# Optimization experiments

Hardware: AMD Instinct MI355X
Metric: run time of the kernel (lower is better)

## Reference

```python
import jax, jax.numpy as jnp
from jax import lax
import numpy as np

D_MODEL = 1024
BATCH = 8
SEQ = 2048
DEPTH = 4
DEC_BATCH = 16
DEC_SEQ = 16
PAST_LEN = 1024

CHUNK = 64
SB_HEADS = 6
SB_DIM = 64
SB_WIDTH = SB_HEADS * SB_DIM
SB_BLOCK = 128
POOL_WINDOWS = (2, 4, 8, 16)
POOL_GROUPS = 4
POOL_GDIM = 64
POOL_WIDTH = POOL_GROUPS * POOL_GDIM
POOL_HIST = max(POOL_WINDOWS) - 1
GLA_HEADS = 4
GLA_DK = 96
GLA_DV = 96
GLA_KW = GLA_HEADS * GLA_DK
GLA_VW = GLA_HEADS * GLA_DV
GLA_RANK = 16
GLA_TAU = 16.0
N_BRANCH = 3
MEM_LEN = 256
X_HEADS = 4
X_DIM = D_MODEL // X_HEADS
FF = -(-8 * D_MODEL // (3 * 256)) * 256
EPS = 1e-6
IN_SPLITS = (SB_WIDTH, SB_WIDTH, SB_WIDTH, POOL_WIDTH, GLA_KW, GLA_KW, GLA_VW, GLA_VW, GLA_RANK, D_MODEL, D_MODEL, D_MODEL)
IN_WIDTH = 3 * SB_WIDTH + POOL_WIDTH + 2 * GLA_KW + 2 * GLA_VW + GLA_RANK + N_BRANCH * D_MODEL


def rmsnorm(x, g):
    xf = x.astype(jnp.float32)
    y = xf * lax.rsqrt(jnp.mean(xf * xf, axis=-1, keepdims=True) + EPS)
    return (y * g.astype(jnp.float32)).astype(x.dtype)


def stick_breaking(q, k, v, q_pos, k_pos):
    z = jnp.einsum('bqhd,bkhd->bhqk', q, k).astype(jnp.float32) * (q.shape[-1] ** -0.5)
    mask = (k_pos[None, :] < q_pos[:, None])[None, None]
    log_beta = jax.nn.log_sigmoid(z)
    log_fail = jnp.where(mask, jax.nn.log_sigmoid(-z), 0.0)
    after = lax.cumsum(log_fail, axis=3, reverse=True) - log_fail
    w = jnp.where(mask, jnp.exp(log_beta + after), 0.0)
    return jnp.einsum('bhqk,bkhd->bqhd', w.astype(v.dtype), v)


def sb_prompt(q, k, v):
    B, T, H, D = q.shape
    nb = T // SB_BLOCK
    pos = jnp.arange(T)
    qb = q.reshape(B, nb, SB_BLOCK, H, D).swapaxes(0, 1)
    pb = pos.reshape(nb, SB_BLOCK)
    ob = lax.map(lambda a: stick_breaking(a[0], k, v, a[1], pos), (qb, pb))
    return ob.swapaxes(0, 1).reshape(B, T, H, D)


def pool_mix(u, hist, pos0):
    B, T, C = u.shape
    full = jnp.concatenate([hist.astype(u.dtype), u], axis=1)
    ff = full.astype(jnp.float32)
    cs = jnp.concatenate([jnp.zeros((B, 1, C), jnp.float32), jnp.cumsum(ff, axis=1)], axis=1)
    pos = pos0 + jnp.arange(T)
    P = POOL_HIST
    outs = []
    for g, w in enumerate(POOL_WINDOWS):
        sl = slice(g * POOL_GDIM, (g + 1) * POOL_GDIM)
        s = cs[:, P + 1:P + 1 + T, sl] - cs[:, P + 1 - w:P + 1 - w + T, sl]
        cnt = jnp.minimum(pos + 1, w).astype(jnp.float32)
        outs.append(s / cnt[None, :, None])
    pooled = jnp.concatenate(outs, axis=-1) - ff[:, P:]
    return pooled.astype(u.dtype), full[:, -POOL_HIST:]


def gla(q, k, v, log_a, S0, L):
    B, T, H, DK = q.shape
    DV = v.shape[-1]
    n = T // L

    def to_chunks(a):
        return a.reshape(B, n, L, H, a.shape[-1]).swapaxes(0, 1).astype(jnp.float32)

    causal = jnp.tril(jnp.ones((L, L), bool))[None, :, :, None, None]

    def step(S, inp):
        qc, kc, vc, ac = inp
        b = jnp.cumsum(ac, axis=1)
        o_inter = jnp.einsum('blhk,bhkv->blhv', qc * jnp.exp(b), S)
        rel = b[:, :, None] - b[:, None, :]
        decay = jnp.exp(jnp.where(causal, rel, -jnp.inf))
        att = jnp.einsum('bthk,bshk,btshk->bhts', qc, kc, decay)
        o_intra = jnp.einsum('bhts,bshv->bthv', att, vc)
        bL = b[:, -1]
        S_new = jnp.exp(bL)[..., None] * S + jnp.einsum('bshk,bshv->bhkv', kc * jnp.exp(bL[:, None] - b), vc)
        return S_new, o_inter + o_intra

    S, o = lax.scan(step, S0.astype(jnp.float32), (to_chunks(q), to_chunks(k), to_chunks(v), to_chunks(log_a)))
    return S, o.swapaxes(0, 1).reshape(B, T, H, DV)


def token_mixers(h, p, l, sb_past, pool_hist, S0, pos0, gla_chunk):
    B, T, _ = h.shape
    idx = np.cumsum(np.array(IN_SPLITS))[:-1].tolist()
    qa, ka, va, u, qc, kc, vc, gc, lr, ga, gb, gcg = jnp.split(h @ p['w_in'][l], idx, axis=-1)
    qa = qa.reshape(B, T, SB_HEADS, SB_DIM)
    ka = ka.reshape(B, T, SB_HEADS, SB_DIM)
    va = va.reshape(B, T, SB_HEADS, SB_DIM)
    if sb_past is None:
        oa = sb_prompt(qa, ka, va)
    else:
        K = jnp.concatenate([sb_past[0].astype(ka.dtype), ka], axis=1)
        V = jnp.concatenate([sb_past[1].astype(va.dtype), va], axis=1)
        oa = stick_breaking(qa, K, V, pos0 + jnp.arange(T), jnp.arange(K.shape[1]))
    oa = oa.reshape(B, T, SB_WIDTH)
    pooled, pool_new = pool_mix(u, pool_hist, pos0)
    ob = jnp.einsum('btgc,gcd->btgd', pooled.reshape(B, T, POOL_GROUPS, POOL_GDIM), p['w_pool'][l])
    ob = ob.reshape(B, T, POOL_WIDTH) * p['pool_scale'][l]
    log_a = jax.nn.log_sigmoid((lr @ p['w_gla_a2'][l] + p['b_gla_a'][l]).astype(jnp.float32)) / GLA_TAU
    S_new, oc = gla((qc * (GLA_DK ** -0.5)).reshape(B, T, GLA_HEADS, GLA_DK),
                    kc.reshape(B, T, GLA_HEADS, GLA_DK),
                    vc.reshape(B, T, GLA_HEADS, GLA_DV),
                    log_a.reshape(B, T, GLA_HEADS, GLA_DK), S0, gla_chunk)
    oc = rmsnorm(oc, p['gla_norm'][l].reshape(GLA_HEADS, GLA_DV)).reshape(B, T, GLA_VW)
    oc = (oc * jax.nn.silu(gc.astype(jnp.float32))).astype(h.dtype)
    merged = (jax.nn.sigmoid(ga) * (oa @ p['w_branch_a'][l])
              + jax.nn.sigmoid(gb) * (ob @ p['w_branch_b'][l])
              + jax.nn.sigmoid(gcg) * (oc @ p['w_branch_c'][l]))
    out = (merged @ p['w_mix_out'][l]).astype(h.dtype)
    return out, ka, va, pool_new, S_new


def mem_kv(mem, g, wk, wv):
    B, M, _ = mem.shape
    m = rmsnorm(mem, g)
    return (m @ wk).reshape(B, M, X_HEADS, X_DIM), (m @ wv).reshape(B, M, X_HEADS, X_DIM)


def cross_attn(h, mk, mv, wq, wo):
    B, T, _ = h.shape
    q = (h @ wq).reshape(B, T, X_HEADS, X_DIM)
    s = jnp.einsum('bthd,bmhd->bhtm', q, mk.astype(q.dtype)).astype(jnp.float32) * (X_DIM ** -0.5)
    pr = jax.nn.softmax(s, axis=-1).astype(h.dtype)
    o = jnp.einsum('bhtm,bmhd->bthd', pr, mv.astype(h.dtype)).reshape(B, T, D_MODEL)
    return o @ wo


def swiglu(h, w_in, w_out):
    g, u = jnp.split(h @ w_in, 2, axis=-1)
    return (jax.nn.silu(g) * u) @ w_out


def layer(x, p, l, sb_past, pool_hist, S0, mk, mv, pos0, gla_chunk):
    h = rmsnorm(x, p['norm_mix_pre'][l])
    mix, k_new, v_new, pool_new, S_new = token_mixers(h, p, l, sb_past, pool_hist, S0, pos0, gla_chunk)
    x = x + rmsnorm(mix, p['norm_mix_post'][l]).astype(x.dtype)
    h = rmsnorm(x, p['norm_x_pre'][l])
    x = x + rmsnorm(cross_attn(h, mk, mv, p['w_xq'][l], p['w_xo'][l]), p['norm_x_post'][l]).astype(x.dtype)
    h = rmsnorm(x, p['norm_ffn_pre'][l])
    x = x + rmsnorm(swiglu(h, p['w_ffn_in'][l], p['w_ffn_out'][l]), p['norm_ffn_post'][l]).astype(x.dtype)
    return x, k_new, v_new, pool_new, S_new


def setup_inputs(seed: int = 0) -> dict:
    key = jax.random.key(seed)
    ks = jax.random.split(key, 40)
    f32 = jnp.float32

    def nrm(k, shape, fan_in):
        return jax.random.normal(k, shape, f32) * (fan_in ** -0.5)

    def gain(k, shape):
        return 1.0 + 0.05 * jax.random.normal(k, shape, f32)

    L = DEPTH
    return {
        'x_prompt': jax.random.normal(ks[0], (BATCH, SEQ, D_MODEL), f32),
        'x_sample': jax.random.normal(ks[1], (DEC_BATCH, DEC_SEQ, D_MODEL), f32),
        'mem_prompt': jax.random.normal(ks[2], (BATCH, MEM_LEN, D_MODEL), f32),
        'cache_sb_k': jax.random.normal(ks[3], (L, DEC_BATCH, PAST_LEN, SB_HEADS, SB_DIM), f32),
        'cache_sb_v': jax.random.normal(ks[4], (L, DEC_BATCH, PAST_LEN, SB_HEADS, SB_DIM), f32),
        'state_pool': jax.random.normal(ks[5], (L, DEC_BATCH, POOL_HIST, POOL_WIDTH), f32),
        'state_gla': jax.random.normal(ks[6], (L, DEC_BATCH, GLA_HEADS, GLA_DK, GLA_DV), f32),
        'cache_mem_k': jax.random.normal(ks[7], (L, DEC_BATCH, MEM_LEN, X_HEADS, X_DIM), f32),
        'cache_mem_v': jax.random.normal(ks[8], (L, DEC_BATCH, MEM_LEN, X_HEADS, X_DIM), f32),
        'w_in': nrm(ks[9], (L, D_MODEL, IN_WIDTH), D_MODEL),
        'w_gla_a2': nrm(ks[10], (L, GLA_RANK, GLA_KW), GLA_RANK),
        'b_gla_a': 0.1 * jax.random.normal(ks[11], (L, GLA_KW), f32),
        'gla_norm': gain(ks[12], (L, GLA_VW)),
        'w_pool': nrm(ks[13], (L, POOL_GROUPS, POOL_GDIM, POOL_GDIM), POOL_GDIM),
        'pool_scale': 1.0 + 0.1 * jax.random.normal(ks[14], (L, POOL_WIDTH), f32),
        'w_branch_a': nrm(ks[15], (L, SB_WIDTH, D_MODEL), SB_WIDTH),
        'w_branch_b': nrm(ks[16], (L, POOL_WIDTH, D_MODEL), POOL_WIDTH),
        'w_branch_c': nrm(ks[17], (L, GLA_VW, D_MODEL), GLA_VW),
        'w_mix_out': nrm(ks[18], (L, D_MODEL, D_MODEL), D_MODEL),
        'mem_norm': gain(ks[19], (L, D_MODEL)),
        'w_xq': nrm(ks[20], (L, D_MODEL, D_MODEL), D_MODEL),
        'w_xk': nrm(ks[21], (L, D_MODEL, D_MODEL), D_MODEL),
        'w_xv': nrm(ks[22], (L, D_MODEL, D_MODEL), D_MODEL),
        'w_xo': nrm(ks[23], (L, D_MODEL, D_MODEL), D_MODEL),
        'w_ffn_in': nrm(ks[24], (L, D_MODEL, 2 * FF), D_MODEL),
        'w_ffn_out': nrm(ks[25], (L, FF, D_MODEL), FF),
        'norm_mix_pre': gain(ks[26], (L, D_MODEL)),
        'norm_mix_post': gain(ks[27], (L, D_MODEL)),
        'norm_x_pre': gain(ks[28], (L, D_MODEL)),
        'norm_x_post': gain(ks[29], (L, D_MODEL)),
        'norm_ffn_pre': gain(ks[30], (L, D_MODEL)),
        'norm_ffn_post': gain(ks[31], (L, D_MODEL)),
    }


def reference(x_prompt, x_sample, mem_prompt, cache_sb_k, cache_sb_v, state_pool, state_gla,
              cache_mem_k, cache_mem_v, w_in, w_gla_a2, b_gla_a, gla_norm, w_pool, pool_scale,
              w_branch_a, w_branch_b, w_branch_c, w_mix_out, mem_norm, w_xq, w_xk, w_xv, w_xo,
              w_ffn_in, w_ffn_out, norm_mix_pre, norm_mix_post, norm_x_pre, norm_x_post,
              norm_ffn_pre, norm_ffn_post):
    p = dict(w_in=w_in, w_gla_a2=w_gla_a2, b_gla_a=b_gla_a, gla_norm=gla_norm, w_pool=w_pool,
             pool_scale=pool_scale, w_branch_a=w_branch_a, w_branch_b=w_branch_b,
             w_branch_c=w_branch_c, w_mix_out=w_mix_out, w_xq=w_xq, w_xo=w_xo,
             w_ffn_in=w_ffn_in, w_ffn_out=w_ffn_out, norm_mix_pre=norm_mix_pre,
             norm_mix_post=norm_mix_post, norm_x_pre=norm_x_pre, norm_x_post=norm_x_post,
             norm_ffn_pre=norm_ffn_pre, norm_ffn_post=norm_ffn_post)
    B = x_prompt.shape[0]
    Ts = x_sample.shape[1]
    yp, ys = x_prompt, x_sample
    kp, vp, poolp, glap, mkp, mvp = [], [], [], [], [], []
    kss, vss, pools, glas = [], [], [], []
    pool_zero = jnp.zeros((B, POOL_HIST, POOL_WIDTH), x_prompt.dtype)
# ... rest of the reference not shown
```

## Files before the change

kernel.hip:

```cpp
#include <hip/hip_runtime.h>
#include <hip/hip_cooperative_groups.h>
#include <cstdio>
#include <cstdint>
namespace cg = cooperative_groups;

namespace pg8 {
#define PG8_LAS __attribute__((address_space(3)))
typedef unsigned short bf16_t;
typedef short bf16x8 __attribute__((ext_vector_type(8)));
typedef float f32x4 __attribute__((ext_vector_type(4)));
typedef unsigned u32x4 __attribute__((ext_vector_type(4)));
typedef unsigned u32x2 __attribute__((ext_vector_type(2)));
constexpr int BM = 256, BK = 64, HALF = 128, HTB = HALF * BK * 2  , STAGE_BYTES = 8 * HTB, NXCD = 8, WGM = 8;

__host__ __device__ __forceinline__ int lds_byte(int r, int c) { const int st = (r >> 4) * 2 + (c >> 5), rr = r & 15, cc = c & 31, ob = rr * 64 + cc * 2; return st * 1024 + (ob ^ (((ob >> 9) & 1) << 5)); }
__host__ __device__ __forceinline__ void stage_rc(int b, int& R, int& C) { const int st = b / 1024, sb = b % 1024, swz = sb ^ (((sb >> 9) & 1) << 5); R = (st >> 1) * 16 + swz / 64; C = (st & 1) * 32 + (swz % 64) / 2; }
__host__ __device__ __forceinline__ int perm32(int rho) { const int n = rho >> 4, i = rho & 15; return 8 * (i >> 2) + 4 * n + (i & 3); }

struct Unit { int pm, pn; const char* a; const char* b; };
struct Gemm { int K, lda, ldb; };

struct TileOrder {
    int nM, nN, G, c, lda, ldb; const char* A; const char* B;
    __device__ void init(const void* A_, int lda_, const void* B_, int ldb_, int, int nM_, int nN_, int G_, int c_) {
// ... 550 lines not shown
        *(LAS u32x4*)(KS + lane * 72 + 8 * wv) = kr;
#pragma unroll
        for (int i = 0; i < 4; ++i) { const unsigned w = vr[i]; VT[(8 * wv + 2 * i) * 72 + lane] = (unsigned short)(w & 0xffffu); VT[(8 * wv + 2 * i + 1) * 72 + lane] = (unsigned short)(w >> 16); }
        __syncthreads();
        if (jt > 0) { kr = *(const u32x4*)(kbase + (size_t)(64 * (jt - 1) + lane) * NINP); vr = *(const u32x4*)(vbase + (size_t)(64 * (jt - 1) + lane) * NINP); }
        if (64 * jt < q0 + 31) {
            f32x16 z[2];
#pragma unroll
            for (int kb = 0; kb < 2; ++kb) {
                f32x16 acc;
#pragma unroll
                for (int i = 0; i < 16; ++i) acc[i] = 0.f;
#pragma unroll
                for (int kk = 0; kk < 4; ++kk) { const bf16x8 a = *(const LAS bf16x8*)(KS + (32 * kb + c) * 72 + 16 * kk + 8 * hi); acc = MFMA32(a, qf[kk], acc); }
                z[kb] = acc;
            }
            f32x16 e[2]; float T[8];
            const int sbase = 64 * jt + 4 * hi;
#pragma unroll
            for (int kb = 0; kb < 2; ++kb)
#pragma unroll
                for (int g = 0; g < 4; ++g) {
                    float lf[4];
#pragma unroll
                    for (int j = 0; j < 4; ++j) {
                        const int r = 4 * g + j; const float zz = z[kb][r] * 0.125f; const bool valid = (sbase + 32 * kb + 8 * g + j) < tq;
                        const float sp = softplusf_(zz); lf[j] = valid ? -sp : 0.f; z[kb][r] = valid ? zz - sp : -1.0e30f;
                    }
                    e[kb][4 * g + 3] = 0.f; e[kb][4 * g + 2] = lf[3]; e[kb][4 * g + 1] = lf[3] + lf[2]; e[kb][4 * g + 0] = lf[3] + lf[2] + lf[1];
                    T[kb * 4 + g] = e[kb][4 * g + 0] + lf[0];
                }
            float Tp[8], X[8];
#pragma unroll
            for (int gi = 0; gi < 8; ++gi) Tp[gi] = __shfl_xor(T[gi], 32);
            X[7] = 0.f;
#pragma unroll
            for (int gi = 6; gi >= 0; --gi) X[gi] = X[gi + 1] + (T[gi + 1] + Tp[gi + 1]);
            const float total = X[0] + (T[0] + Tp[0]);
#pragma unroll
            for (int kb = 0; kb < 2; ++kb)
#pragma unroll
                for (int g = 0; g < 4; ++g) {
                    const int gi = kb * 4 + g; const float off = R + X[gi] + (hi == 0 ? Tp[gi] : 0.f);
#pragma unroll
                    for (int j = 0; j < 4; ++j) { const int r = 4 * g + j; z[kb][r] = __expf(z[kb][r] + off + e[kb][r]); }
                }
            R += total;
#pragma unroll
            for (int kb = 0; kb < 2; ++kb)
#pragma unroll
                for (int s2 = 0; s2 < 2; ++s2) {
                    u32x4 pw; pw.x = pk2(z[kb][8 * s2 + 0], z[kb][8 * s2 + 1]); pw.y = pk2(z[kb][8 * s2 + 2], z[kb][8 * s2 + 3]); pw.z = pk2(z[kb][8 * s2 + 4], z[kb][8 * s2 + 5]); pw.w = pk2(z[kb][8 * s2 + 6], z[kb][8 * s2 + 7]);
                    const bf16x8 pb = __builtin_bit_cast(bf16x8, pw);
                    const int ko = 32 * kb + 16 * s2 + 4 * hi;
                    { const s16x4 lo = *(const LAS s16x4*)(VT + c * 72 + ko), hh = *(const LAS s16x4*)(VT + c * 72 + ko + 8);
                      const bf16x8 va = __builtin_shufflevector(lo, hh, 0, 1, 2, 3, 4, 5, 6, 7); o0 = MFMA32(va, pb, o0); }
                    { const s16x4 lo = *(const LAS s16x4*)(VT + (c + 32) * 72 + ko), hh = *(const LAS s16x4*)(VT + (c + 32) * 72 + ko + 8);
                      const bf16x8 va = __builtin_shufflevector(lo, hh, 0, 1, 2, 3, 4, 5, 6, 7); o1 = MFMA32(va, pb, o1); }
                }
        }
    }
    bf16_t* op = (bf16_t*)(p.ws + WS_OA) + (rowbase + tq) * 384 + h * 64 + 4 * hi;
#pragma unroll
    for (int g = 0; g < 4; ++g) {
        u32x2 w; w.x = pk2(o0[4 * g], o0[4 * g + 1]); w.y = pk2(o0[4 * g + 2], o0[4 * g + 3]); *(u32x2*)(op + 8 * g) = w;
        w.x = pk2(o1[4 * g], o1[4 * g + 1]); w.y = pk2(o1[4 * g + 2], o1[4 * g + 3]); *(u32x2*)(op + 32 + 8 * g) = w;
    }
}

DI void sb_sample_unit(const Ctx& p, int l, int b, int h, LAS unsigned char* lds) {
    const bf16_t* proj = (const bf16_t*)(p.ws + WS_PROJ);
    LAS float* qs = (LAS float*)lds;
    LAS float* Z = qs + 1024;
    LAS float* RED = Z + 16 * 1056;
    const int tid = pg8::tid_(), lane = tid & 63, wv = tid >> 6;
    const size_t srow = (size_t)MP + b * 16;
    for (int i = tid; i < 1024; i += NTHR) qs[i] = bf2f(proj[(srow + (i >> 6)) * NINP + C_QA + h * 64 + (i & 63)]) * 0.125f;
    __syncthreads();
    {
        float a0[16], a1[16];
#pragma unroll
        for (int i = 0; i < 16; ++i) { a0[i] = 0.f; a1[i] = 0.f; }
        const float* k0p = p.in[I_CSK] + ((((size_t)l * DB + b) * PAST + tid) * 6 + h) * 64; const float* k1p = k0p + (size_t)512 * 6 * 64;
        for (int d4 = 0; d4 < 16; ++d4) {
            const f32x4 ka = *(const f32x4*)(k0p + 4 * d4), kb = *(const f32x4*)(k1p + 4 * d4);
#pragma unroll
            for (int i = 0; i < 16; ++i) { const f32x4 q = *(const LAS f32x4*)(qs + i * 64 + 4 * d4);
                a0[i] += (q[0] * ka[0] + q[1] * ka[1]) + (q[2] * ka[2] + q[3] * ka[3]); a1[i] += (q[0] * kb[0] + q[1] * kb[1]) + (q[2] * kb[2] + q[3] * kb[3]); }
        }
#pragma unroll
        for (int i = 0; i < 16; ++i) { Z[i * 1056 + tid] = a0[i]; Z[i * 1056 + tid + 512] = a1[i]; }
        if (tid < 256) {
            const int i = tid >> 4, j = tid & 15; const bf16_t* kp = proj + (srow + j) * NINP + C_KA + h * 64; float s = 0.f;
            for (int d = 0; d < 64; ++d) s += qs[i * 64 + d] * bf2f(kp[d]);
            Z[i * 1056 + 1024 + j] = s;
        }
    }
    __syncthreads();
    for (int qq = 0; qq < 2; ++qq) {
        const int i = 2 * wv + qq, lim = PAST + i; LAS float* zr = Z + i * 1056;
        const int st = 17 * lane, en = (st + 17 < 1040) ? st + 17 : 1040;
        float tot = 0.f;
        for (int s = st; s < en; ++s) if (s < lim) tot -= softplusf_(zr[s]);
        float incl = tot;
#pragma unroll
        for (int o = 1; o < 64; o <<= 1) { const float t = __shfl_down(incl, o); if (lane + o < 64) incl += t; }
        float run = incl - tot;
        for (int s = en - 1; s >= st; --s) {
            const float zz = zr[s]; float w = 0.f;
            if (s < lim) { const float sp = softplusf_(zz); w = __expf(zz - sp + run); run -= sp; }
            zr[s] = w;
        }
    }
    __syncthreads();
    {
        const int d = tid & 63, g = tid >> 6;
        float o[16];
#pragma unroll
        for (int i = 0; i < 16; ++i) o[i] = 0.f;
        const float* vp = p.in[I_CSV] + (((size_t)l * DB + b) * PAST * 6 + h) * 64 + d;
        for (int s = 130 * g; s < 130 * g + 130; ++s) {
            const float v = s < PAST ? vp[(size_t)s * 384] : bf2f(proj[(srow + (s - PAST)) * NINP + C_VA + h * 64 + d]);
#pragma unroll
            for (int i = 0; i < 16; ++i) o[i] += Z[i * 1056 + s] * v;
        }
#pragma unroll
        for (int i = 0; i < 16; ++i) RED[(g * 16 + i) * 64 + d] = o[i];
    }
    __syncthreads();
    for (int i = tid; i < 1024; i += NTHR) {
        const int qi = i >> 6, d = i & 63; float s = 0.f;
#pragma unroll
        for (int g = 0; g < 8; ++g) s += RED[(g * 16 + qi) * 64 + d];
        ((bf16_t*)(p.ws + WS_OA))[(srow + qi) * 384 + h * 64 + d] = f2bf(s);
    }
}

DI void pool_unit(const Ctx& p, int l, int unit) {
    const bf16_t* proj = (const bf16_t*)(p.ws + WS_PROJ); bf16_t* pooled = (bf16_t*)(p.ws + WS_POOLED);
    const int tid = pg8::tid_(), ch = tid & 255, w = 2 << (ch >> 6);
    for (int i = 0; i < 32; ++i) {
        const int row = unit * 64 + (tid >> 8) + 2 * i;
        float s = 0.f, cnt, u0;
        if (row < MP) {
            const int t = row & (SEQ - 1); const int n = (t + 1 < w) ? t + 1 : w; cnt = (float)n;
            const bf16_t* up = proj + (size_t)row * NINP + C_U + ch; u0 = bf2f(up[0]);
            for (int j = 0; j < n; ++j) s += bf2f(*(up - (size_t)j * NINP));
            if (t >= SEQ - 15) p.out[O_POOLP + ((size_t)(l * NB + (row >> 11)) * 15 + (t - (SEQ - 15))) * 256 + ch] = u0;
        } else {
            const int rs = row - MP, b = rs >> 4, t = rs & 15; cnt = (float)w;
            const bf16_t* up = proj + (size_t)row * NINP + C_U + ch; u0 = bf2f(up[0]);
            const float* hist = p.in[I_SPOOL] + ((size_t)(l * DB + b) * 15) * 256 + ch;
            for (int j = 0; j < w; ++j) { const int tt = t - j; s += tt >= 0 ? bf2f(*(up - (size_t)j * NINP)) : hist[(15 + tt) * 256]; }
            if (t >= 1) p.out[O_POOLS + ((size_t)(l * DB + b) * 15 + (t - 1)) * 256 + ch] = u0;
        }
        pooled[(size_t)row * 256 + ch] = f2bf(s / cnt - u0);
    }
}


DI void kvout_unit(const Ctx& p, int l, int unit) {
    const bf16_t* proj = (const bf16_t*)(p.ws + WS_PROJ);
    for (int i = pg8::tid_(); i < 64 * 96; i += NTHR) {
        const int r = i / 96, ch = i % 96, row = unit * 64 + r;
        const u32x4 w = *(const u32x4*)(proj + (size_t)row * NINP + C_KA + 8 * ch);
        const bool isv = ch >= 48; const int c = 8 * (isv ? ch - 48 : ch);
        float* dst = (row < MP) ? p.out + (isv ? O_VP : O_KP) + ((size_t)l * MP + row) * 384 + c : p.out + (isv ? O_VS : O_KS) + ((size_t)l * MS + (row - MP)) * 384 + c;
        *(f32x4*)dst = (f32x4){bflo(w.x), bfhi(w.x), bflo(w.y), bfhi(w.y)}; *(f32x4*)(dst + 4) = (f32x4){bflo(w.z), bfhi(w.z), bflo(w.w), bfhi(w.w)};
    }
}
DI void memout_unit(const Ctx& p, int unit) {
    const bf16_t* mkv = (const bf16_t*)(p.ws + WS_MKV);
    for (int i = pg8::tid_(); i < 16 * 256; i += NTHR) {
        const int r = i >> 8, ch = i & 255, row = unit * 16 + r, col = 8 * ch;
        const u32x4 w = *(const u32x4*)(mkv + (size_t)row * 2048 + col);
        float* dst = p.out + (col >= 1024 ? O_MVP : O_MKP) + (size_t)row * D + (col & 1023);
        *(f32x4*)dst = (f32x4){bflo(w.x), bfhi(w.x), bflo(w.y), bfhi(w.y)}; *(f32x4*)(dst + 4) = (f32x4){bflo(w.z), bfhi(w.z), bflo(w.w), bfhi(w.w)};
    }
}
DI void memvt_unit(const Ctx& p, int unit) {
    const int l = unit >> 7, nb = (unit >> 3) & 15, b = unit & 7, tid = pg8::tid_(), n = nb * 64 + (tid & 63), wv = tid >> 6;
    const bf16_t* src = (const bf16_t*)(p.ws + WS_MKV) + ((size_t)l * 2048 + b * 256) * 2048 + 1024 + n;
    bf16_t* dst = (bf16_t*)(p.ws + WS_MEMVT) + ((size_t)l * 1024 + n) * 2048 + b * 256;
    for (int c = wv; c < 32; c += 8) {
        unsigned v[8];
#pragma unroll
        for (int j = 0; j < 8; ++j) v[j] = src[(size_t)(8 * c + j) * 2048];
        u32x4 w; w.x = v[0] | (v[1] << 16); w.y = v[2] | (v[3] << 16); w.z = v[4] | (v[5] << 16); w.w = v[6] | (v[7] << 16);
        *(u32x4*)(dst + 8 * c) = w;
    }
}

DI void gla_decay(const Ctx& p, int l, int h, size_t row0, int ntok, LAS unsigned char* lds) {
    const bf16_t* proj = (const bf16_t*)(p.ws + WS_PROJ);
    LAS float* Bc = (LAS float*)lds; LAS float* LR = (LAS float*)(lds + 24576); LAS float* A2 = (LAS float*)(lds + 28672); LAS float* BIA = (LAS float*)(lds + 34816); LAS float* SEG = (LAS float*)(lds + 35200);
    const int tid = pg8::tid_();
    for (int i = tid; i < 64 * 16; i += NTHR) { const int t = i >> 4, r = i & 15; LR[i] = t < ntok ? bf2f(proj[(row0 + t) * NINP + C_LR + r]) : 0.f; }
    for (int i = tid; i < 16 * 96; i += NTHR) { const int r = i / 96, k = i % 96; A2[i] = p.in[I_WA2][((size_t)l * 16 + r) * 384 + h * 96 + k]; }
    if (tid < 96) BIA[tid] = p.in[I_BA][l * 384 + h * 96 + tid];
    __syncthreads();
    for (int i = tid; i < 64 * 96; i += NTHR) {
        const int t = i / 96, k = i % 96; float s = BIA[k];
#pragma unroll
        for (int r = 0; r < 16; ++r) s += LR[t * 16 + r] * A2[r * 96 + k];
        Bc[i] = t < ntok ? -softplusf_(-s) * (1.f / 16.f) : 0.f;
    }
    __syncthreads();
// ... 33 lines not shown
}
DI void gla_scan(const Ctx& p, int l) {
    const int gt = blockIdx.x * NTHR + pg8::tid_(), NT = gridDim.x * NTHR;
    const float* KV = (const float*)(p.ws + WS_GKV); const float* DEC = (const float*)(p.ws + WS_GDEC); float* SP = (float*)(p.ws + WS_GSP);
    for (int e = gt; e < 32 * GK * GK; e += NT) {
        const int bh = e / (GK * GK), kv = e % (GK * GK), k = kv / GK; float S = 0.f;
#pragma unroll 4
        for (int c = 0; c < 32; ++c) { const size_t gu = (size_t)bh * 32 + c; SP[gu * (GK * GK) + kv] = S; S = DEC[gu * 96 + k] * S + KV[gu * (GK * GK) + kv]; }
        p.out[O_GLAP + ((size_t)l * 32 + bh) * (GK * GK) + kv] = S;
    }
    for (int e = gt; e < 64 * GK * GK; e += NT) {
        const int bh = e / (GK * GK), kv = e % (GK * GK), k = kv / GK; const size_t gu = (size_t)NGU_P + bh;
        const float S0 = p.in[I_SGLA][((size_t)l * 64 + bh) * (GK * GK) + kv];
        p.out[O_GLAS + ((size_t)l * 64 + bh) * (GK * GK) + kv] = DEC[gu * 96 + k] * S0 + KV[gu * (GK * GK) + kv];
    }
}
DI void gla_stage3_unit(const Ctx& p, int l, int gu, LAS unsigned char* lds) {
    const bf16_t* proj = (const bf16_t*)(p.ws + WS_PROJ);
    size_t row0; int ntok, bh, h; gla_unit_rows(gu, row0, ntok, bh, h);
    gla_decay(p, l, h, row0, ntok, lds);
    LAS float* Bc = (LAS float*)lds;
    LAS unsigned short* QP = (LAS unsigned short*)(lds + 36864);
    LAS unsigned short* KP = QP + 64 * 104;
    LAS unsigned short* VT = KP + 64 * 104;
    LAS unsigned short* ST = VT + 96 * 72;
    LAS unsigned short* ATT = ST + 96 * 104;
    const int tid = pg8::tid_(), lane = tid & 63, wv = tid >> 6, fr = lane & 15, fq = lane >> 4;
    const float* Sprev = gu < NGU_P ? (const float*)(p.ws + WS_GSP) + (size_t)gu * (GK * GK) : p.in[I_SGLA] + ((size_t)l * 64 + bh) * (GK * GK);
    for (int i = tid; i < 64 * 96; i += NTHR) {
        const int t = i / 96, k = i % 96; float qv = 0.f, kv = 0.f, vv = 0.f;
        if (t < ntok) { const bf16_t* rp = proj + (row0 + t) * NINP + h * 96 + k; const float bb = Bc[i];
            qv = bf2f(rp[C_QC]) * 0.10206207261596575f * __expf(bb); kv = bf2f(rp[C_KC]) * __expf(-bb); vv = bf2f(rp[C_VC]); }
        QP[t * 104 + k] = f2bf(qv); KP[t * 104 + k] = f2bf(kv); VT[k * 72 + t] = f2bf(vv);
    }
    for (int i = tid; i < 96 * 96; i += NTHR) { const int k = i / 96, v = i % 96; ST[v * 104 + k] = f2bf(Sprev[i]); }
    __syncthreads();
    for (int tile = 2 * wv; tile < 2 * wv + 2; ++tile) {
        const int ti = tile >> 2, si = tile & 3; f32x4 acc = {0.f, 0.f, 0.f, 0.f};
        if (si <= ti) {
#pragma unroll
            for (int ks = 0; ks < 3; ++ks) { const bf16x8 a = *(const LAS bf16x8*)(QP + (16 * ti + fr) * 104 + 32 * ks + 8 * fq), bb = *(const LAS bf16x8*)(KP + (16 * si + fr) * 104 + 32 * ks + 8 * fq); acc = MFMA16(a, bb, acc); }
        }
#pragma unroll
        for (int j = 0; j < 4; ++j) { const int t = 16 * ti + 4 * fq + j, s = 16 * si + fr; ATT[t * 72 + s] = f2bf(s <= t ? acc[j] : 0.f); }
    }
    __syncthreads();
    LAS float* OT = Bc;
    for (int tile = wv; tile < 24; tile += 8) {
        const int ti = tile / 6, vi = tile % 6; f32x4 acc = {0.f, 0.f, 0.f, 0.f};
#pragma unroll
        for (int ks = 0; ks < 2; ++ks) { const bf16x8 a = *(const LAS bf16x8*)(ATT + (16 * ti + fr) * 72 + 32 * ks + 8 * fq), bb = *(const LAS bf16x8*)(VT + (16 * vi + fr) * 72 + 32 * ks + 8 * fq); acc = MFMA16(a, bb, acc); }
#pragma unroll
        for (int ks = 0; ks < 3; ++ks) { const bf16x8 a = *(const LAS bf16x8*)(QP + (16 * ti + fr) * 104 + 32 * ks + 8 * fq), bb = *(const LAS bf16x8*)(ST + (16 * vi + fr) * 104 + 32 * ks + 8 * fq); acc = MFMA16(a, bb, acc); }
#pragma unroll
        for (int j = 0; j < 4; ++j) OT[(16 * ti + 4 * fq + j) * 96 + 16 * vi + fr] = acc[j];
    }
    __syncthreads();
    bf16_t* oc = (bf16_t*)(p.ws + WS_OC);
    for (int tt = 0; tt < 8; ++tt) {
        const int t = wv * 8 + tt; if (t >= ntok) break;
        const float a0 = OT[t * 96 + lane], a1 = lane < 32 ? OT[t * 96 + 64 + lane] : 0.f;
        const float rs = rsqrtf(wave_sum(a0 * a0 + a1 * a1) * (1.f / 96.f) + EPS);
        const bf16_t* gp = proj + (row0 + t) * NINP + C_GC + h * 96; const float* gn = p.in[I_GLAN] + l * 384 + h * 96;
        { const float g = bf2f(gp[lane]); oc[(row0 + t) * 384 + h * 96 + lane] = f2bf(a0 * rs * gn[lane] * g * sigmoidf_(g)); }
        if (lane < 32) { const float g = bf2f(gp[64 + lane]); oc[(row0 + t) * 384 + h * 96 + 64 + lane] = f2bf(a1 * rs * gn[64 + lane] * g * sigmoidf_(g)); }
    }
}

DI void cross_sample_unit(const Ctx& p, int l, int b, int h, LAS unsigned char* lds) {
    LAS float* qs = (LAS float*)lds;
    LAS float* S = qs + 16 * 256;
    LAS float* PART = S + 16 * 260;
    const bf16_t* Q = (const bf16_t*)(p.ws + WS_Q);
    const int tid = pg8::tid_(), lane = tid & 63, wv = tid >> 6;
    const size_t srow = (size_t)MP + b * 16;
    for (int i = tid; i < 16 * 256; i += NTHR) qs[i] = bf2f(Q[(srow + (i >> 8)) * D + h * 256 + (i & 255)]) * 0.0625f;
    __syncthreads();
    const int m = tid & 255, half = tid >> 8;
    {
        float acc[16];
#pragma unroll
        for (int i = 0; i < 16; ++i) acc[i] = 0.f;
        const float* kp = p.in[I_CMK] + ((((size_t)l * DB + b) * 256 + m) * 4 + h) * 256 + 128 * half;
        for (int d4 = 0; d4 < 32; ++d4) {
            const f32x4 kv = *(const f32x4*)(kp + 4 * d4);
#pragma unroll
            for (int i = 0; i < 16; ++i) { const f32x4 q = *(const LAS f32x4*)(qs + i * 256 + 128 * half + 4 * d4); acc[i] += (q[0] * kv[0] + q[1] * kv[1]) + (q[2] * kv[2] + q[3] * kv[3]); }
        }
#pragma unroll
        for (int i = 0; i < 16; ++i) PART[(half * 16 + i) * 256 + m] = acc[i];
    }
    __syncthreads();
    for (int qq = 0; qq < 2; ++qq) {
        const int i = 2 * wv + qq; float v[4], mx = -3.0e38f;
#pragma unroll
        for (int j = 0; j < 4; ++j) { v[j] = PART[i * 256 + lane + 64 * j] + PART[(16 + i) * 256 + lane + 64 * j]; mx = fmaxf(mx, v[j]); }
        mx = wave_max(mx); float sum = 0.f;
#pragma unroll
        for (int j = 0; j < 4; ++j) { v[j] = __expf(v[j] - mx); sum += v[j]; }
        sum = wave_sum(sum); const float inv = 1.f / sum;
#pragma unroll
        for (int j = 0; j < 4; ++j) S[i * 260 + lane + 64 * j] = v[j] * inv;
    }
    __syncthreads();
    {
        float acc[16];
#pragma unroll
        for (int i = 0; i < 16; ++i) acc[i] = 0.f;
        const float* vp = p.in[I_CMV] + ((((size_t)l * DB + b) * 256 + 128 * half) * 4 + h) * 256 + m;
        for (int kk = 0; kk < 128; ++kk) {
            const float v = vp[(size_t)kk * 1024];
#pragma unroll
            for (int i = 0; i < 16; ++i) acc[i] += S[i * 260 + 128 * half + kk] * v;
        }
#pragma unroll
        for (int i = 0; i < 16; ++i) PART[(half * 16 + i) * 256 + m] = acc[i];
    }
    __syncthreads();
    bf16_t* O = (bf16_t*)(p.ws + WS_O);
    for (int i = tid; i < 16 * 256; i += NTHR) { const int qi = i >> 8, d = i & 255; O[(srow + qi) * D + h * 256 + d] = f2bf(PART[qi * 256 + d] + PART[(16 + qi) * 256 + d]); }
}

constexpr int PH_PER_LAYER = 15, N_PHASES = 1 + DEPTH * PH_PER_LAYER;
#define RUN_GEMM(EpiT, E, Aptr, lda_, Bptr, ldb_, K_, pm0_, nM_, nN_) do { const pg8::Gemm g_{(K_), (lda_), (ldb_)}; pg8::TileOrder S_; S_.init((Aptr), (lda_), (Bptr), (ldb_), (pm0_), (nM_), (nN_), G, bx); \
        pg8::gemm_phase<EpiT, pg8::TileOrder, true, true>(lds, g_, S_, (E)); } while (0)

__global__ void __launch_bounds__(NTHR, 2) fwd_kernel(Params p) {
    extern __shared__ __attribute__((aligned(16))) unsigned char lds_raw[];
#define PROJ ((bf16_t*)(ws + WS_PROJ))
#define H ((bf16_t*)(ws + WS_H))
#define MERGED ((bf16_t*)(ws + WS_MERGED))
#define Y ((bf16_t*)(ws + WS_Y))
#define QB ((bf16_t*)(ws + WS_Q))
#define PB ((bf16_t*)(ws + WS_P))
#define OB ((bf16_t*)(ws + WS_O))
#define ACT ((bf16_t*)(ws + WS_ACT))

    {
        volatile LAS unsigned* st0 = (volatile LAS unsigned*)((LAS unsigned char*)lds_raw + LDS_MISC + 32);
        if (pg8::tid_() == 0) { st0[0] = 0u; st0[1] = 0u; }
        __syncthreads();
    }
    XcdBarrier xbar = xcd_barrier_post((unsigned*)(p.ws + WS_CTL) + CW_BAR, (volatile LAS unsigned*)((LAS unsigned char*)lds_raw + LDS_MISC + 32));
    if (p.ph_lo == 0) {
        prologue(p, (LAS unsigned char*)lds_raw);
        if (blockIdx.x == 0 && pg8::tid_() == 0) {
            const float** tab = (const float**)(p.ws + WS_TAB);
#pragma unroll
            for (int i = 0; i < N_IN; ++i) tab[i] = p.in[i];
        }
        if (p.ph_hi > 1) cg::this_grid().sync();
    }
    for (int ph = p.ph_lo > 1 ? p.ph_lo : 1; ph < p.ph_hi; ++ph) {
        unsigned ldsb = (unsigned)(size_t)(LAS unsigned char*)lds_raw; asm volatile("" : "+s"(ldsb));
        LAS unsigned char* lds = (LAS unsigned char*)(size_t)ldsb;
        volatile LAS int* slot = (volatile LAS int*)(lds + LDS_MISC);
        unsigned char* ws = p.ws; asm volatile("" : "+s"(ws));
        Ctx c; c.ws = ws; c.in.t = (const float* const*)(ws + WS_TAB); c.out = p.out;
        unsigned* ctl = (unsigned*)(ws + WS_CTL);
        int G = gridDim.x, bx = blockIdx.x; asm volatile("" : "+s"(G), "+s"(bx));
        {
            const int l = (ph - 1) / PH_PER_LAYER, st = (ph - 1) % PH_PER_LAYER;
            switch (st) {
            case 0: {
                EpiBf16 E{PROJ, NINP, 0xffff};
                RUN_GEMM(EpiBf16, E, H, D, ws + WS_WIN + l * SZ_WIN, D, D, 0, MA / 256, NINP / 256);
                if (l == 0) {
                    const pg8::Gemm g{D, D, D}; MemKvOrder S{G, bx, (const char*)(ws + WS_MN), (const char*)(ws + WS_WKV)};
                    EpiBf16 E2{(bf16_t*)(ws + WS_MKV), 2048, 7};
                    pg8::gemm_phase<EpiBf16, MemKvOrder, true, true>(lds, g, S, E2);
                }
            } break;
            case 1: {
                unsigned* ctr = ctl + 64 * ph;
                constexpr int U_SBP = 384, U_SBS = U_SBP + DB * 6, U_GLA = U_SBS + NGU, U_POOL = U_GLA + MA / 64, U_KV = U_POOL + MA / 64, U_MO = U_KV + 512, U_VT = U_MO + 512;
                const int U_ALL = l == 0 ? U_VT : U_KV;
                for (;;) {
                    const int u = next_work(ctr, slot); if (u >= U_ALL) break;
                    if (u < U_SBP) { const int qb = 7 - u / 48, bh = u % 48; sb_prompt_unit(c, bh / 6, bh % 6, qb, lds); }
                    else if (u < U_SBS) { const int v = u - U_SBP; sb_sample_unit(c, l, v / 6, v % 6, lds); }
                    else if (u < U_GLA) gla_stage1_unit(c, l, u - U_SBS, lds);
                    else if (u < U_POOL) pool_unit(c, l, u - U_GLA);
                    else if (u < U_KV) kvout_unit(c, l, u - U_POOL);
                    else if (u < U_MO) memout_unit(c, u - U_KV);
                    else memvt_unit(c, u - U_MO);
                }
            } break;
            case 2: gla_scan(c, l); break;
            case 3: {
                unsigned* ctr = ctl + 64 * ph;
                for (;;) { const int u = next_work(ctr, slot); if (u >= NGU) break; gla_stage3_unit(c, l, u, lds); }
            } break;
            case 4: {
                EpiGate E1{MERGED, PROJ, C_GA, 0}, E2{MERGED, PROJ, C_GB, 1}, E3{MERGED, PROJ, C_GCG, 1};
                RUN_GEMM(EpiGate, E1, ws + WS_OA, 384, ws + WS_WBA + l * SZ_WBA, 384, 384, 0, MA / 256, 4);
                RUN_GEMM(EpiGate, E2, ws + WS_POOLED, 256, ws + WS_WBB + l * SZ_WBB, 256, 256, 0, MA / 256, 4);
                RUN_GEMM(EpiGate, E3, ws + WS_OC, 384, ws + WS_WBC + l * SZ_WBA, 384, 384, 0, MA / 256, 4);
            } break;
            case 5: { EpiBf16 E{Y, D, 0xffff}; RUN_GEMM(EpiBf16, E, MERGED, D, ws + WS_WMIX + l * SZ_WSQ, D, D, 0, MA / 256, 4); } break;
            case 6: norm_phase(c, c.in[I_NMIXPOST] + l * D, c.in[I_NXPRE] + l * D, G, bx); break;
            case 7: { EpiBf16 E{QB, D, 0xffff}; RUN_GEMM(EpiBf16, E, H, D, ws + WS_WXQ + l * SZ_WSQ, D, D, 0, MA / 256, 4); } break;
            case 8: {
                const pg8::Gemm g{256, D, 2048}; CrossOrder S{G, bx, (const char*)QB, (const char*)(ws + WS_MKV + (size_t)l * 2 * SZ_WKV), 0};
                EpiSoftmax E{PB, (LAS float*)(lds + LDS_X)};
                pg8::gemm_phase<EpiSoftmax, CrossOrder, true, true>(lds, g, S, E);
            } break;
            case 9: {
                const pg8::Gemm g{256, D, 2048}; CrossOrder S{G, bx, (const char*)PB, (const char*)(ws + WS_MEMVT + (size_t)l * SZ_WKV), 1};
                EpiBf16 E{OB, D, 0xffff};
                pg8::gemm_phase<EpiBf16, CrossOrder, true, true>(lds, g, S, E);
                for (int u = bx; u < DB * 4; u += G) { __syncthreads(); cross_sample_unit(c, l, u >> 2, u & 3, lds); }
            } break;
            case 10: { EpiBf16 E{Y, D, 0xffff}; RUN_GEMM(EpiBf16, E, OB, D, ws + WS_WXO + l * SZ_WSQ, D, D, 0, MA / 256, 4); } break;
            case 11: norm_phase(c, c.in[I_NXPOST] + l * D, c.in[I_NFPRE] + l * D, G, bx); break;
            case 12: { EpiSwiglu E{ACT}; RUN_GEMM(EpiSwiglu, E, H, D, ws + WS_WF1 + l * SZ_WF1, D, D, 0, MA / 256, FF2 / 256); } break;
            case 13: { EpiBf16 E{Y, D, 0xffff}; RUN_GEMM(EpiBf16, E, ACT, FF, ws + WS_WF2 + l * SZ_WF2, FF, FF, 0, MA / 256, 4); } break;
            default: norm_phase(c, c.in[I_NFPOST] + l * D, l < DEPTH - 1 ? c.in[I_NMIXPRE] + (l + 1) * D : nullptr, G, bx); break;
            }
        }
        if (ph + 1 < p.ph_hi) { if ((ph - 1) % PH_PER_LAYER == 8) { __threadfence(); __syncthreads(); } else xcd_barrier(xbar); }
    }
}

extern "C" void kernel_launch(void* const* d_in, const int* in_sizes, int n_in, void* d_out, int out_size, void* d_ws, size_t ws_size, hipStream_t stream) {
    static int grid = 0;
    if (grid == 0) {
        if (n_in != N_IN || (size_t)out_size != O_END || ws_size < WS_END) { fprintf(stderr, "kernel_launch: unexpected shapes: n_in %d out %d ws %zu (need %zu)\n", n_in, out_size, ws_size, (size_t)WS_END); grid = -1; return; }
        int dev = 0, cus = 0, per_cu = 0;
        (void)hipGetDevice(&dev); (void)hipDeviceGetAttribute(&cus, hipDeviceAttributeMultiprocessorCount, dev);
        (void)hipFuncSetAttribute((const void*)fwd_kernel, hipFuncAttributeMaxDynamicSharedMemorySize, LDS_BYTES);
        if (hipOccupancyMaxActiveBlocksPerMultiprocessor(&per_cu, (const void*)fwd_kernel, NTHR, LDS_BYTES) != hipSuccess || per_cu < 1) { fprintf(stderr, "kernel_launch: occupancy query gave %d\n", per_cu); per_cu = 1; }
        (void)hipGetLastError();
        grid = cus * per_cu;
    }
    if (grid < 0) return;
    (void)hipMemsetAsync((char*)d_ws + WS_CTL, 0, CTL_BYTES, stream);
    Params p{};
    for (int i = 0; i < N_IN; ++i) p.in[i] = (const float*)d_in[i];
    p.out = (float*)d_out; p.ws = (unsigned char*)d_ws;
#ifdef MULTI_LAUNCH
    for (int ph = 0; ph < N_PHASES; ++ph) { p.ph_lo = ph; p.ph_hi = ph + 1; hipLaunchKernelGGL(fwd_kernel, dim3(grid), dim3(NTHR), LDS_BYTES, stream, p); }
#else
    p.ph_lo = 0; p.ph_hi = N_PHASES;
    void* args[] = {&p};
    const hipError_t e = hipLaunchCooperativeKernel((const void*)fwd_kernel, dim3(grid), dim3(NTHR), args, LDS_BYTES, stream);
    if (e != hipSuccess) fprintf(stderr, "kernel_launch: cooperative launch failed: %s (grid %d)\n", hipGetErrorString(e), grid);
#endif
}
```

Before: 7.381 ms.

## Split sample rows into skinny split-K MFMA GEMMs and reorder attention work units

The sample rows (DB*16 = 256) were padded into the big 256-row-tile GEMMs. They are now handled by a separate skinny split-K MFMA kernel for the gate, mix, cross-Q, cross-out and FFN-down projections, so the main tiled GEMMs cover only the prompt rows. Sample stick-breaking units are moved to the front of the work queue so the long decode units start first. The sample attention loops get unrolling and batched loads to expose more memory-level parallelism. The skinny GEMM adds an LDS reduction and extra passes over the grid, and may read the weights less efficiently than the big tiles did.

New measurement: 6.712 ms. -9.1%, faster.

```diff
diff --git a/kernel.hip b/kernel.hip
--- a/kernel.hip
+++ b/kernel.hip
@@ -656,6 +656,7 @@
 #pragma unroll
         for (int i = 0; i < 16; ++i) { a0[i] = 0.f; a1[i] = 0.f; }
         const float* k0p = p.in[I_CSK] + ((((size_t)l * DB + b) * PAST + tid) * 6 + h) * 64; const float* k1p = k0p + (size_t)512 * 6 * 64;
+#pragma unroll 4
         for (int d4 = 0; d4 < 16; ++d4) {
             const f32x4 ka = *(const f32x4*)(k0p + 4 * d4), kb = *(const f32x4*)(k1p + 4 * d4);
 #pragma unroll
@@ -693,10 +694,14 @@
 #pragma unroll
         for (int i = 0; i < 16; ++i) o[i] = 0.f;
         const float* vp = p.in[I_CSV] + (((size_t)l * DB + b) * PAST * 6 + h) * 64 + d;
-        for (int s = 130 * g; s < 130 * g + 130; ++s) {
-            const float v = s < PAST ? vp[(size_t)s * 384] : bf2f(proj[(srow + (s - PAST)) * NINP + C_VA + h * 64 + d]);
-#pragma unroll
-            for (int i = 0; i < 16; ++i) o[i] += Z[i * 1056 + s] * v;
+        for (int s0 = 130 * g; s0 < 130 * g + 130; s0 += 10) {
+            float v[10];
+#pragma unroll
+            for (int j = 0; j < 10; ++j) { const int s = s0 + j; v[j] = s < PAST ? vp[(size_t)s * 384] : bf2f(proj[(srow + (s - PAST)) * NINP + C_VA + h * 64 + d]); }
+#pragma unroll
+            for (int j = 0; j < 10; ++j)
+#pragma unroll
+                for (int i = 0; i < 16; ++i) o[i] += Z[i * 1056 + s0 + j] * v[j];
         }
 #pragma unroll
         for (int i = 0; i < 16; ++i) RED[(g * 16 + i) * 64 + d] = o[i];
@@ -896,6 +901,7 @@
 #pragma unroll
         for (int i = 0; i < 16; ++i) acc[i] = 0.f;
         const float* kp = p.in[I_CMK] + ((((size_t)l * DB + b) * 256 + m) * 4 + h) * 256 + 128 * half;
+#pragma unroll 8
         for (int d4 = 0; d4 < 32; ++d4) {
             const f32x4 kv = *(const f32x4*)(kp + 4 * d4);
 #pragma unroll
@@ -922,10 +928,14 @@
 #pragma unroll
         for (int i = 0; i < 16; ++i) acc[i] = 0.f;
         const float* vp = p.in[I_CMV] + ((((size_t)l * DB + b) * 256 + 128 * half) * 4 + h) * 256 + m;
-        for (int kk = 0; kk < 128; ++kk) {
-            const float v = vp[(size_t)kk * 1024];
-#pragma unroll
-            for (int i = 0; i < 16; ++i) acc[i] += S[i * 260 + 128 * half + kk] * v;
+        for (int k0 = 0; k0 < 128; k0 += 8) {
+            float v[8];
+#pragma unroll
+            for (int j = 0; j < 8; ++j) v[j] = vp[(size_t)(k0 + j) * 1024];
+#pragma unroll
+            for (int j = 0; j < 8; ++j)
+#pragma unroll
+                for (int i = 0; i < 16; ++i) acc[i] += S[i * 260 + 128 * half + k0 + j] * v[j];
         }
 #pragma unroll
         for (int i = 0; i < 16; ++i) PART[(half * 16 + i) * 256 + m] = acc[i];
@@ -933,6 +943,43 @@
     __syncthreads();
     bf16_t* O = (bf16_t*)(p.ws + WS_O);
     for (int i = tid; i < 16 * 256; i += NTHR) { const int qi = i >> 8, d = i & 255; O[(srow + qi) * D + h * 256 + d] = f2bf(PART[qi * 256 + d] + PART[(16 + qi) * 256 + d]); }
+}
+
+struct SkBf16 { bf16_t* O; int ldc; DI void operator()(int row, int col, f32x4 v) const { u32x2 w; w.x = pk2(v[0], v[1]); w.y = pk2(v[2], v[3]); *(u32x2*)(O + (size_t)(MP + row) * ldc + col) = w; } };
+struct SkGate { bf16_t* merged; const bf16_t* proj; int goff; int accum;
+    DI void operator()(int row, int col, f32x4 v) const {
+        const u32x2 g = *(const u32x2*)(proj + (size_t)(MP + row) * NINP + goff + col); bf16_t* mp = merged + (size_t)(MP + row) * D + col;
+        u32x2 pm2 = {0u, 0u}; if (accum) pm2 = *(const u32x2*)mp;
+        u32x2 w; w.x = pk2(sigmoidf_(bflo(g.x)) * v[0] + bflo(pm2.x), sigmoidf_(bfhi(g.x)) * v[1] + bfhi(pm2.x)); w.y = pk2(sigmoidf_(bflo(g.y)) * v[2] + bflo(pm2.y), sigmoidf_(bfhi(g.y)) * v[3] + bfhi(pm2.y));
+        *(u32x2*)mp = w; } };
+template <class EF> DI void skinny_gemm(const bf16_t* A, int lda, const bf16_t* Bt, int ldb, int K, int N, int G, int bx, LAS unsigned char* lds, const EF& ef) {
+    const int tid = pg8::tid_(), lane = tid & 63, wv = tid >> 6, fr = lane & 15, fq = lane >> 4, nks = K >> 5, nunits = 4 * (N >> 4);
+    LAS f32x4* red = (LAS f32x4*)lds;
+    for (int u = bx; u < nunits; u += G) {
+        const int rb = u & 3, cb = u >> 2;
+        f32x4 acc[4];
+#pragma unroll
+        for (int i = 0; i < 4; ++i) acc[i] = (f32x4){0.f, 0.f, 0.f, 0.f};
+        const bf16_t* bp = Bt + (size_t)(16 * cb + fr) * ldb + 8 * fq; const bf16_t* ap = A + (size_t)(64 * rb + fr) * lda + 8 * fq;
+        for (int ks = wv; ks < nks; ks += 8) {
+            const bf16x8 bb = *(const bf16x8*)(bp + 32 * ks);
+            bf16x8 aa[4];
+#pragma unroll
+            for (int i = 0; i < 4; ++i) aa[i] = *(const bf16x8*)(ap + (size_t)(16 * i) * lda + 32 * ks);
+#pragma unroll
+            for (int i = 0; i < 4; ++i) acc[i] = MFMA16(bb, aa[i], acc[i]);
+        }
+#pragma unroll
+        for (int i = 0; i < 4; ++i) red[(wv * 4 + i) * 64 + lane] = acc[i];
+        __syncthreads();
+        if (tid < 256) {
+            const int i = tid >> 6; f32x4 s = red[i * 64 + lane];
+#pragma unroll
+            for (int w = 1; w < 8; ++w) s = s + red[(w * 4 + i) * 64 + lane];
+            ef(64 * rb + 16 * i + fr, 16 * cb + 4 * fq, s);
+        }
+        __syncthreads();
+    }
 }
 
 constexpr int PH_PER_LAYER = 15, N_PHASES = 1 + DEPTH * PH_PER_LAYER;
@@ -991,8 +1038,8 @@
                 const int U_ALL = l == 0 ? U_VT : U_KV;
                 for (;;) {
                     const int u = next_work(ctr, slot); if (u >= U_ALL) break;
-                    if (u < U_SBP) { const int qb = 7 - u / 48, bh = u % 48; sb_prompt_unit(c, bh / 6, bh % 6, qb, lds); }
-                    else if (u < U_SBS) { const int v = u - U_SBP; sb_sample_unit(c, l, v / 6, v % 6, lds); }
+                    if (u < DB * 6) sb_sample_unit(c, l, u / 6, u % 6, lds);
+                    else if (u < U_SBS) { const int v = u - DB * 6, qb = 7 - v / 48, bh = v % 48; sb_prompt_unit(c, bh / 6, bh % 6, qb, lds); }
                     else if (u < U_GLA) gla_stage1_unit(c, l, u - U_SBS, lds);
                     else if (u < U_POOL) pool_unit(c, l, u - U_GLA);
                     else if (u < U_KV) kvout_unit(c, l, u - U_POOL);
@@ -1007,13 +1054,19 @@
             } break;
             case 4: {
                 EpiGate E1{MERGED, PROJ, C_GA, 0}, E2{MERGED, PROJ, C_GB, 1}, E3{MERGED, PROJ, C_GCG, 1};
-                RUN_GEMM(EpiGate, E1, ws + WS_OA, 384, ws + WS_WBA + l * SZ_WBA, 384, 384, 0, MA / 256, 4);
-                RUN_GEMM(EpiGate, E2, ws + WS_POOLED, 256, ws + WS_WBB + l * SZ_WBB, 256, 256, 0, MA / 256, 4);
-                RUN_GEMM(EpiGate, E3, ws + WS_OC, 384, ws + WS_WBC + l * SZ_WBA, 384, 384, 0, MA / 256, 4);
+                RUN_GEMM(EpiGate, E1, ws + WS_OA, 384, ws + WS_WBA + l * SZ_WBA, 384, 384, 0, MP / 256, 4);
+                RUN_GEMM(EpiGate, E2, ws + WS_POOLED, 256, ws + WS_WBB + l * SZ_WBB, 256, 256, 0, MP / 256, 4);
+                RUN_GEMM(EpiGate, E3, ws + WS_OC, 384, ws + WS_WBC + l * SZ_WBA, 384, 384, 0, MP / 256, 4);
+                { SkGate F1{MERGED, PROJ, C_GA, 0}, F2{MERGED, PROJ, C_GB, 1}, F3{MERGED, PROJ, C_GCG, 1};
+                  skinny_gemm((const bf16_t*)(ws + WS_OA) + (size_t)MP * 384, 384, (const bf16_t*)(ws + WS_WBA + l * SZ_WBA), 384, 384, D, G, bx, lds, F1);
+                  skinny_gemm((const bf16_t*)(ws + WS_POOLED) + (size_t)MP * 256, 256, (const bf16_t*)(ws + WS_WBB + l * SZ_WBB), 256, 256, D, G, bx, lds, F2);
+                  skinny_gemm((const bf16_t*)(ws + WS_OC) + (size_t)MP * 384, 384, (const bf16_t*)(ws + WS_WBC + l * SZ_WBA), 384, 384, D, G, bx, lds, F3); }
             } break;
-            case 5: { EpiBf16 E{Y, D, 0xffff}; RUN_GEMM(EpiBf16, E, MERGED, D, ws + WS_WMIX + l * SZ_WSQ, D, D, 0, MA / 256, 4); } break;
+            case 5: { EpiBf16 E{Y, D, 0xffff}; RUN_GEMM(EpiBf16, E, MERGED, D, ws + WS_WMIX + l * SZ_WSQ, D, D, 0, MP / 256, 4);
+                SkBf16 F{Y, D}; skinny_gemm((const bf16_t*)MERGED + (size_t)MP * D, D, (const bf16_t*)(ws + WS_WMIX + l * SZ_WSQ), D, D, D, G, bx, lds, F); } break;
             case 6: norm_phase(c, c.in[I_NMIXPOST] + l * D, c.in[I_NXPRE] + l * D, G, bx); break;
-            case 7: { EpiBf16 E{QB, D, 0xffff}; RUN_GEMM(EpiBf16, E, H, D, ws + WS_WXQ + l * SZ_WSQ, D, D, 0, MA / 256, 4); } break;
+            case 7: { EpiBf16 E{QB, D, 0xffff}; RUN_GEMM(EpiBf16, E, H, D, ws + WS_WXQ + l * SZ_WSQ, D, D, 0, MP / 256, 4);
+                SkBf16 F{QB, D}; skinny_gemm((const bf16_t*)H + (size_t)MP * D, D, (const bf16_t*)(ws + WS_WXQ + l * SZ_WSQ), D, D, D, G, bx, lds, F); } break;
             case 8: {
                 const pg8::Gemm g{256, D, 2048}; CrossOrder S{G, bx, (const char*)QB, (const char*)(ws + WS_MKV + (size_t)l * 2 * SZ_WKV), 0};
                 EpiSoftmax E{PB, (LAS float*)(lds + LDS_X)};
@@ -1025,10 +1078,12 @@
                 pg8::gemm_phase<EpiBf16, CrossOrder, true, true>(lds, g, S, E);
                 for (int u = bx; u < DB * 4; u += G) { __syncthreads(); cross_sample_unit(c, l, u >> 2, u & 3, lds); }
             } break;
-            case 10: { EpiBf16 E{Y, D, 0xffff}; RUN_GEMM(EpiBf16, E, OB, D, ws + WS_WXO + l * SZ_WSQ, D, D, 0, MA / 256, 4); } break;
+            case 10: { EpiBf16 E{Y, D, 0xffff}; RUN_GEMM(EpiBf16, E, OB, D, ws + WS_WXO + l * SZ_WSQ, D, D, 0, MP / 256, 4);
+                SkBf16 F{Y, D}; skinny_gemm((const bf16_t*)OB + (size_t)MP * D, D, (const bf16_t*)(ws + WS_WXO + l * SZ_WSQ), D, D, D, G, bx, lds, F); } break;
             case 11: norm_phase(c, c.in[I_NXPOST] + l * D, c.in[I_NFPRE] + l * D, G, bx); break;
             case 12: { EpiSwiglu E{ACT}; RUN_GEMM(EpiSwiglu, E, H, D, ws + WS_WF1 + l * SZ_WF1, D, D, 0, MA / 256, FF2 / 256); } break;
-            case 13: { EpiBf16 E{Y, D, 0xffff}; RUN_GEMM(EpiBf16, E, ACT, FF, ws + WS_WF2 + l * SZ_WF2, FF, FF, 0, MA / 256, 4); } break;
+            case 13: { EpiBf16 E{Y, D, 0xffff}; RUN_GEMM(EpiBf16, E, ACT, FF, ws + WS_WF2 + l * SZ_WF2, FF, FF, 0, MP / 256, 4);
+                SkBf16 F{Y, D}; skinny_gemm((const bf16_t*)ACT + (size_t)MP * FF, FF, (const bf16_t*)(ws + WS_WF2 + l * SZ_WF2), FF, FF, D, G, bx, lds, F); } break;
             default: norm_phase(c, c.in[I_NFPOST] + l * D, l < DEPTH - 1 ? c.in[I_NMIXPRE] + (l + 1) * D : nullptr, G, bx); break;
             }
         }
```
